# Optimization experiments

Hardware: AMD Instinct MI355X
Metric: run time of the kernel (lower is better)

## Reference

```python
"""One layer of a hybrid decoder trunk with sandwich RMSNorm.

Token-mixing sub-layer: parallel branches with learned gates (Griffin/Hawk style merge).
  h = RMSNorm_pre(x); one combined input projection h @ w_in whose columns are split into
  [RWKV-7 r,k,v + decay / in-context-rate / gate low-rank downs | S5 input u | two per-channel gates].
  Branch A: RWKV-7 time mixing (data-dependent decay, vector-valued delta-rule state).
  Branch B: S5 diagonal complex SSM over channel groups of 16, 64 complex states per group,
            ZOH discretisation, associative scan, Re(C s) + D u, then GELU + sigmoid GLU.
  Each branch -> D_MODEL via its own projection, merged as sigmoid(gA)*A + sigmoid(gB)*B,
  then one output projection; post-RMSNorm output added to the residual.
Channel sub-layer: gated MLP with a causal depthwise conv (width 3) between up-projection and
  activation; sandwich RMSNorm.
Input x: (BATCH, SEQ, D_MODEL) float32; output: (BATCH, SEQ, D_MODEL).
"""
import math
import jax, jax.numpy as jnp
from jax import lax

D_MODEL = 1024
BATCH = 8
SEQ = 4096
DEPTH = 1

RWKV_WIDTH = D_MODEL // 2
RWKV_HEAD = 64
RWKV_HEADS = RWKV_WIDTH // RWKV_HEAD
DECAY_RANK = 64
AAA_RANK = 64
GATE_RANK = 128
RWKV_SPLITS = (RWKV_WIDTH, 2 * RWKV_WIDTH, 3 * RWKV_WIDTH,
               3 * RWKV_WIDTH + DECAY_RANK, 3 * RWKV_WIDTH + DECAY_RANK + AAA_RANK)
N_RWKV_COLS = 3 * RWKV_WIDTH + DECAY_RANK + AAA_RANK + GATE_RANK
LNX_EPS = 64e-5
S5_WIDTH = D_MODEL // 2
S5_GROUP = 16
S5_GROUPS = S5_WIDTH // S5_GROUP
S5_STATE = 64
STEP_MIN = 1e-3
STEP_MAX = 1e-1
N_IN_COLS = N_RWKV_COLS + S5_WIDTH + 2 * D_MODEL
D_FF = 256 * ((8 * D_MODEL // 3 + 255) // 256)
CONV_WIDTH = 3
NORM_EPS = 1e-6


def rms_norm(x, g):
    xf = x.astype(jnp.float32)
    y = xf * lax.rsqrt(jnp.mean(xf * xf, axis=-1, keepdims=True) + NORM_EPS)
    return y.astype(x.dtype) * g


def token_shift(p, mu):
    prev = jnp.pad(p, ((0, 0), (1, 0), (0, 0)))[:, :-1]
    return p + (prev - p) * mu


def wkv7_scan(r, decay, k, v, a_vec, b_vec):
    bsz, _, nh, n = r.shape

    def step(S, inp):
        r_t, w_t, k_t, v_t, a_t, b_t = inp
        sa = jnp.einsum('bhij,bhj->bhi', S, a_t)
        S = (S * w_t[:, :, None, :] + sa[..., None] * b_t[:, :, None, :]
             + v_t[..., None] * k_t[:, :, None, :])
        return S, jnp.einsum('bhij,bhj->bhi', S, r_t)

    xs = tuple(jnp.moveaxis(t, 1, 0) for t in (r, decay, k, v, a_vec, b_vec))
    S0 = jnp.zeros((bsz, nh, n, n), jnp.float32)
    _, ys = lax.scan(step, S0, xs)
    return jnp.moveaxis(ys, 0, 1)


def rwkv7_branch(p, mu, w0, w2, a0, a2, g2, k_k, k_a, r_k, lnx_w, lnx_b):
    dtype = p.dtype
    f32 = jnp.float32
    bsz, L, _ = p.shape
    p = token_shift(p.astype(f32), mu.astype(f32))
    r, k, v, wd, ad, gd = jnp.split(p, RWKV_SPLITS, axis=-1)
    w = -jax.nn.softplus(-(w0 + jnp.tanh(wd) @ w2)) - 0.5
    decay = jnp.exp(-jnp.exp(w))
    a = jax.nn.sigmoid(a0 + ad @ a2)
    g = jax.nn.sigmoid(gd) @ g2
    hs = (bsz, L, RWKV_HEADS, RWKV_HEAD)
    kk = (k * k_k).reshape(hs)
    kk = kk / jnp.maximum(jnp.linalg.norm(kk, axis=-1, keepdims=True), 1e-12)
    k = k * (1.0 + (a - 1.0) * k_a)
    rh, kh, vh = r.reshape(hs), k.reshape(hs), v.reshape(hs)
    ah = a.reshape(hs)
    y = wkv7_scan(rh, decay.reshape(hs), kh, vh, -kk, kk * ah)
    mean = jnp.mean(y, axis=-1, keepdims=True)
    var = jnp.mean(jnp.square(y - mean), axis=-1, keepdims=True)
    y = ((y - mean) * lax.rsqrt(var + LNX_EPS)).reshape(bsz, L, RWKV_WIDTH) * lnx_w + lnx_b
    bonus = jnp.sum(rh * kh * r_k, axis=-1, keepdims=True) * vh
    y = (y + bonus.reshape(bsz, L, RWKV_WIDTH)) * g
    return y.astype(dtype)


def s5_combine(left, right):
    a_i, b_i = left
    a_j, b_j = right
    return a_j * a_i, a_j * b_i + b_j


def s5_branch(u, a_re, a_im, b_re, b_im, c_re, c_im, d, log_step, w_glu, b_glu):
    f32 = jnp.float32
    bsz, L, _ = u.shape
    lam = lax.complex(a_re.astype(f32), a_im.astype(f32))
    dt = jnp.exp(log_step.astype(f32))[:, None]
    a_bar = jnp.exp(lam * dt)
    b_bar = ((a_bar - 1.0) / lam)[..., None] * lax.complex(b_re.astype(f32), b_im.astype(f32))
    c = lax.complex(c_re.astype(f32), c_im.astype(f32))
    ug = u.astype(f32).reshape(bsz, L, S5_GROUPS, S5_GROUP)
    bu = jnp.einsum('gpc,blgc->blgp', b_bar, ug.astype(jnp.complex64))
    a_elems = jnp.broadcast_to(a_bar, (1, L, S5_GROUPS, S5_STATE))
    _, states = lax.associative_scan(s5_combine, (a_elems, bu), axis=1)
    y = jnp.real(jnp.einsum('gcp,blgp->blgc', c, states)) + d.astype(f32).reshape(S5_GROUPS, S5_GROUP) * ug
    y = jax.nn.gelu(y.reshape(bsz, L, S5_WIDTH)).astype(u.dtype)
    return y * jax.nn.sigmoid(y @ w_glu + b_glu)


def conv_ffn(h, w_up, conv_w, conv_b, w_down):
    L = h.shape[1]
    z = h @ w_up
    zp = jnp.pad(z, ((0, 0), (CONV_WIDTH - 1, 0), (0, 0)))
    z = conv_b + sum(conv_w[j] * zp[:, j:j + L] for j in range(CONV_WIDTH))
    gate, val = jnp.split(z, 2, axis=-1)
    return (jax.nn.gelu(gate) * val) @ w_down


def setup_inputs(seed: int = 0) -> dict:
    key = jax.random.key(seed)
    ks = jax.random.split(key, 40)
    f32 = jnp.float32
    Ld, W, G, P, C, F = DEPTH, RWKV_WIDTH, S5_GROUPS, S5_STATE, S5_GROUP, D_FF

    def nrm(k, shape, scale):
        return jax.random.normal(k, shape, f32) * scale

    def gain(k, shape):
        return 1.0 + 0.05 * jax.random.normal(k, shape, f32)

    n = jnp.arange(P, dtype=f32)
    return {
        'x': nrm(ks[0], (BATCH, SEQ, D_MODEL), 1.0),
        'norm_mix_pre': gain(ks[1], (Ld, D_MODEL)),
        'norm_mix_post': gain(ks[2], (Ld, D_MODEL)),
        'norm_ffn_pre': gain(ks[3], (Ld, D_MODEL)),
        'norm_ffn_post': gain(ks[4], (Ld, D_MODEL)),
        'w_in': nrm(ks[5], (Ld, D_MODEL, N_IN_COLS), D_MODEL ** -0.5),
        'b_gate': nrm(ks[6], (Ld, 2 * D_MODEL), 0.02),
        'rwkv_shift_mu': jax.random.uniform(ks[7], (Ld, N_RWKV_COLS), f32, 0.0, 1.0),
        'rwkv_w0': jax.random.uniform(ks[8], (Ld, W), f32, -6.0, -1.0),
        'rwkv_w2': nrm(ks[9], (Ld, DECAY_RANK, W), 0.1 * DECAY_RANK ** -0.5),
        'rwkv_a0': nrm(ks[10], (Ld, W), 0.1),
        'rwkv_a2': nrm(ks[11], (Ld, AAA_RANK, W), 0.1 * AAA_RANK ** -0.5),
        'rwkv_g2': nrm(ks[12], (Ld, GATE_RANK, W), GATE_RANK ** -0.5),
        'rwkv_k_k': 0.85 + 0.05 * jax.random.normal(ks[13], (Ld, W), f32),
        'rwkv_k_a': gain(ks[14], (Ld, W)),
        'rwkv_r_k': nrm(ks[15], (Ld, RWKV_HEADS, RWKV_HEAD), 0.3),
        'rwkv_lnx_w': gain(ks[16], (Ld, W)),
        'rwkv_lnx_b': nrm(ks[17], (Ld, W), 0.02),
        's5_a_re': -0.5 + 0.01 * jax.random.normal(ks[18], (Ld, G, P), f32),
        's5_a_im': math.pi * n + 0.01 * jax.random.normal(ks[19], (Ld, G, P), f32),
        's5_b_re': nrm(ks[20], (Ld, G, P, C), (2 * C) ** -0.5),
        's5_b_im': nrm(ks[21], (Ld, G, P, C), (2 * C) ** -0.5),
        's5_c_re': nrm(ks[22], (Ld, G, C, P), P ** -0.5),
        's5_c_im': nrm(ks[23], (Ld, G, C, P), P ** -0.5),
        's5_d': nrm(ks[24], (Ld, S5_WIDTH), 1.0),
        's5_log_step': jax.random.uniform(ks[25], (Ld, G), f32, math.log(STEP_MIN), math.log(STEP_MAX)),
        's5_w_glu': nrm(ks[26], (Ld, S5_WIDTH, S5_WIDTH), S5_WIDTH ** -0.5),
        's5_b_glu': nrm(ks[27], (Ld, S5_WIDTH), 0.02),
        'w_branch_rwkv': nrm(ks[28], (Ld, W, D_MODEL), W ** -0.5),
        'w_branch_s5': nrm(ks[29], (Ld, S5_WIDTH, D_MODEL), S5_WIDTH ** -0.5),
        'w_out': nrm(ks[30], (Ld, D_MODEL, D_MODEL), D_MODEL ** -0.5),
        'ffn_w_up': nrm(ks[31], (Ld, D_MODEL, 2 * F), D_MODEL ** -0.5),
        'ffn_conv_w': nrm(ks[32], (Ld, CONV_WIDTH, 2 * F), CONV_WIDTH ** -0.5),
        'ffn_conv_b': nrm(ks[33], (Ld, 2 * F), 0.02),
        'ffn_w_down': nrm(ks[34], (Ld, F, D_MODEL), F ** -0.5),
    }


def reference(x, norm_mix_pre, norm_mix_post, norm_ffn_pre, norm_ffn_post, w_in, b_gate,
              rwkv_shift_mu, rwkv_w0, rwkv_w2, rwkv_a0, rwkv_a2, rwkv_g2, rwkv_k_k, rwkv_k_a,
              rwkv_r_k, rwkv_lnx_w, rwkv_lnx_b, s5_a_re, s5_a_im, s5_b_re, s5_b_im, s5_c_re,
              s5_c_im, s5_d, s5_log_step, s5_w_glu, s5_b_glu, w_branch_rwkv, w_branch_s5, w_out,
              ffn_w_up, ffn_conv_w, ffn_conv_b, ffn_w_down):
    for l in range(DEPTH):
        h = rms_norm(x, norm_mix_pre[l])
        proj = h @ w_in[l]
        p_rwkv = proj[..., :N_RWKV_COLS]
        u_s5 = proj[..., N_RWKV_COLS:N_RWKV_COLS + S5_WIDTH]
        gates = jax.nn.sigmoid(proj[..., N_RWKV_COLS + S5_WIDTH:] + b_gate[l])
        g_rwkv, g_s5 = jnp.split(gates, 2, axis=-1)
        o_rwkv = rwkv7_branch(p_rwkv, rwkv_shift_mu[l], rwkv_w0[l], rwkv_w2[l], rwkv_a0[l],
                              rwkv_a2[l], rwkv_g2[l], rwkv_k_k[l], rwkv_k_a[l], rwkv_r_k[l],
                              rwkv_lnx_w[l], rwkv_lnx_b[l]) @ w_branch_rwkv[l]
        o_s5 = s5_branch(u_s5, s5_a_re[l], s5_a_im[l], s5_b_re[l], s5_b_im[l], s5_c_re[l],
                         s5_c_im[l], s5_d[l], s5_log_step[l], s5_w_glu[l], s5_b_glu[l]) @ w_branch_s5[l]
        mixed = (g_rwkv * o_rwkv + g_s5 * o_s5) @ w_out[l]
        x = x + rms_norm(mixed, norm_mix_post[l])
        h = rms_norm(x, norm_ffn_pre[l])
        f = conv_ffn(h, ffn_w_up[l], ffn_conv_w[l], ffn_conv_b[l], ffn_w_down[l])
        x = x + rms_norm(f, norm_ffn_post[l])
    return x
```

## Files before the change

kernel.hip:

```cpp
#include <hip/hip_runtime.h>
#include <cstdio>
#include <cstdint>

#define LAS __attribute__((address_space(3)))
#define GAS __attribute__((address_space(1)))
typedef unsigned short bf16_t;
typedef short bf16x8 __attribute__((ext_vector_type(8)));
typedef float f32x4 __attribute__((ext_vector_type(4)));
typedef float f32x2 __attribute__((ext_vector_type(2)));
typedef unsigned u32x4 __attribute__((ext_vector_type(4)));
typedef unsigned u32x2 __attribute__((ext_vector_type(2)));
typedef GAS unsigned gu32;

constexpr int T = 32768, SEQ = 4096, NB = 8, D = 1024, NIN = 4352, NRW = 1792, RW = 512, FF = 2816, FH = 1408;
constexpr int NHEAD = 8, HD = 64, NCH = 64  , NUNIT = NB * NHEAD * NCH;
constexpr int S5G = 32, S5ROWS = T / 16, UGLD = 384;

constexpr size_t MiB = 1u << 20;
constexpr size_t WS_CTL = 0, CTL_ZERO_BYTES = 1 * MiB;
constexpr size_t WS_WIN = 1 * MiB;
constexpr size_t WS_WUP = WS_WIN + (size_t)NIN * D * 2;
constexpr size_t WS_WDN = WS_WUP + (size_t)2 * FF * D * 2;
constexpr size_t WS_WOUT = WS_WDN + (size_t)D * FF * 2;
constexpr size_t WS_WBRS = WS_WOUT + (size_t)D * D * 2;
constexpr size_t WS_WGLU = WS_WBRS + (size_t)D * D * 2;
constexpr size_t WS_W2T = WS_WGLU + (size_t)RW * RW * 2;
constexpr size_t WS_A2T = WS_W2T + (size_t)RW * 64 * 2;
constexpr size_t WS_G2T = WS_A2T + (size_t)RW * 64 * 2;
constexpr size_t WS_B1A = WS_G2T + (size_t)RW * 128 * 2;
constexpr size_t WS_B1B = WS_B1A + (size_t)S5G * 256 * 256 * 2;
constexpr size_t WS_AL = WS_B1B + (size_t)S5G * 256 * 384 * 2;
constexpr size_t WS_WEND = WS_AL + (size_t)S5G * 64 * 2 * 4;
static_assert(WS_WEND <= 44 * MiB, "weights region");
constexpr size_t WS_XN = 44 * MiB;
constexpr size_t WS_QRT = 44 * MiB, WS_WYT = 76 * MiB;
constexpr size_t WS_MERGED = 44 * MiB, WS_H2 = 44 * MiB, WS_F = 44 * MiB;
constexpr size_t WS_PR = 108 * MiB;
constexpr size_t WS_MIXED = 304 * MiB, WS_STAT1 = 368 * MiB;
constexpr size_t WS_ACT = 108 * MiB;
constexpr size_t WS_STAT2 = 284 * MiB;
constexpr size_t WS_UG = 220 * MiB;
constexpr size_t WS_GATES = 268 * MiB;
constexpr size_t WS_SLOC = 396 * MiB, WS_YSP = 396 * MiB;
constexpr size_t WS_GBUF = 428 * MiB;
constexpr size_t WS_BONUS = 460 * MiB;
constexpr size_t WS_VT = 461 * MiB;
constexpr size_t WS_LRSCR = 493 * MiB;
constexpr size_t WS_Z = 336 * MiB;
constexpr size_t WS_END = 512 * MiB;
constexpr size_t DO_H = 0, DO_GT = 36 * MiB, DO_SST = 96 * MiB, DO_YRS = 0;
constexpr int GLD = 72;

constexpr int CW_BAR = 4096, CW_HF = 32768;
constexpr size_t WS_HZ = 290 * MiB, HZ_BYTES = (size_t)2816 * 4 * 2 * 32 * 8;

constexpr int RING_BYTES = 131072, LDSCTL_OFF = RING_BYTES, MISC_OFF = LDSCTL_OFF + 320, XTRA_OFF = LDSCTL_OFF + 1024, LDS_BYTES = 155648;
constexpr int NWAVES = 8;

#define RLX_AGENT __ATOMIC_RELAXED, __HIP_MEMORY_SCOPE_AGENT
#define LDS_WAIT() asm volatile("s_waitcnt lgkmcnt(0)" ::: "memory")
#define VM_WAIT() asm volatile("s_waitcnt vmcnt(0)" ::: "memory")

typedef __bf16 bf16x2_t __attribute__((ext_vector_type(2)));
__device__ __forceinline__ unsigned cvt_pk_bf16(float lo, float hi) { const f32x2 v = {lo, hi}; return __builtin_bit_cast(unsigned, __builtin_convertvector(v, bf16x2_t)); }
__device__ __forceinline__ float bf_lo(unsigned w) { return __uint_as_float(w << 16); }
__device__ __forceinline__ float bf_hi(unsigned w) { return __uint_as_float(w & 0xffff0000u); }
__device__ __forceinline__ float bf1(bf16_t h) { return __uint_as_float((unsigned)h << 16); }
__device__ __forceinline__ float fexp(float x) { return __builtin_amdgcn_exp2f(x * 1.44269504089f); }
__device__ __forceinline__ float fsigmoid(float x) { return __builtin_amdgcn_rcpf(1.0f + __builtin_amdgcn_exp2f(-1.44269504089f * x)); }
__device__ __forceinline__ float ftanh(float x) { return 1.0f - 2.0f * __builtin_amdgcn_rcpf(1.0f + __builtin_amdgcn_exp2f(2.88539008178f * x)); }
__device__ __forceinline__ float fgelu(float x) { const float u = 0.7978845608f * (x + 0.044715f * x * x * x); return x * fsigmoid(2.0f * u); }
__device__ __forceinline__ void unpack8(u32x4 w, float (&f)[8]) { f[0] = bf_lo(w.x); f[1] = bf_hi(w.x); f[2] = bf_lo(w.y); f[3] = bf_hi(w.y); f[4] = bf_lo(w.z); f[5] = bf_hi(w.z); f[6] = bf_lo(w.w); f[7] = bf_hi(w.w); }
__device__ __forceinline__ u32x4 pack8(const float (&f)[8]) { u32x4 w; w.x = cvt_pk_bf16(f[0], f[1]); w.y = cvt_pk_bf16(f[2], f[3]); w.z = cvt_pk_bf16(f[4], f[5]); w.w = cvt_pk_bf16(f[6], f[7]); return w; }
__device__ __forceinline__ float wave_sum(float v) {
#pragma unroll
    for (int o = 1; o < 64; o <<= 1) v += __shfl_xor(v, o);
    return v;
}

#define XB_TMO      128
#define XB_XCNT(j)  (256  + 64 * (j))
#define XB_XSUB(j)  (1280 + 64 * (j))
#define XB_XGEN(j)  (2304 + 64 * (j))
#define XB_TOP      3328
#define XB_TOPGEN   3392
#define XCD_BAR_WORDS 3456
#define XB_SPIN_CAP (1u << 18)
__device__ __forceinline__ unsigned xb_ld(unsigned* p)              { return __hip_atomic_load(p, __ATOMIC_RELAXED, __HIP_MEMORY_SCOPE_AGENT); }
__device__ __forceinline__ unsigned xb_add(unsigned* p, unsigned v) { return __hip_atomic_fetch_add(p, v, __ATOMIC_RELAXED, __HIP_MEMORY_SCOPE_AGENT); }
__device__ __forceinline__ unsigned xb_xcc_id() { return (unsigned)__builtin_amdgcn_s_getreg((3 << 11) | 20) & 0xFu; }
#define XB_SPIN(cond, bar) do { unsigned _sp = 0; while (cond) { __builtin_amdgcn_s_sleep(1); \
    if ((++_sp & 255u) == 0u) { if (xb_ld(&(bar)[XB_TMO])) break; if (_sp > XB_SPIN_CAP) { atomicAdd(&(bar)[XB_TMO], 1u); break; } } } } while (0)
struct XcdBarrier { unsigned* bar; unsigned x; volatile LAS unsigned* st; };
__device__ __forceinline__ XcdBarrier xcd_barrier_post(unsigned* bar, volatile LAS unsigned* st) {
    XcdBarrier b; b.bar = bar; b.x = xb_xcc_id(); b.st = st;
    if (threadIdx.x == 0) (void)xb_add(&bar[XB_XCNT(b.x)], 1u);
    return b;
}
__device__ __forceinline__ void xcd_barrier_complete(unsigned* bar, unsigned x, unsigned& nloc, unsigned& nx) {
    const unsigned G = gridDim.x * gridDim.y * gridDim.z;
    unsigned sum, cnt, mine, sp = 0u;
    for (;;) {
        sum = 0u; cnt = 0u; mine = 0u;
#pragma unroll
        for (unsigned j = 0; j < 16; ++j) { const unsigned c = xb_ld(&bar[XB_XCNT(j)]); sum += c; cnt += (c > 0u) ? 1u : 0u; mine = (j == x) ? c : mine; }
        if (sum == G) break;
        __builtin_amdgcn_s_sleep(1);
        if ((++sp & 255u) == 0u) { if (xb_ld(&bar[XB_TMO])) break; if (sp > XB_SPIN_CAP) { atomicAdd(&bar[XB_TMO], 1u); break; } }
    }
    nloc = mine > 0u ? mine : 1u; nx = cnt > 0u ? cnt : 1u;
}
__device__ __forceinline__ void xcd_barrier(const XcdBarrier& b) {
    asm volatile("s_waitcnt vmcnt(0)" ::: "memory");
    __syncthreads();
    if (threadIdx.x == 0) {
        unsigned* bar = b.bar;
        __builtin_amdgcn_s_waitcnt(0);
        unsigned nloc = b.st[0], nx = b.st[1];
        if (nloc == 0u) { xcd_barrier_complete(bar, b.x, nloc, nx); b.st[0] = nloc; b.st[1] = nx; }
        const unsigned old = xb_add(&bar[XB_XSUB(b.x)], 1u);
        const unsigned gen = old / nloc;
        if (old + 1u == (gen + 1u) * nloc) {
            __builtin_amdgcn_fence(__ATOMIC_RELEASE, "agent");
            asm volatile("s_waitcnt vmcnt(0)" ::: "memory");
            const unsigned og = xb_add(&bar[XB_TOP], 1u);
            const unsigned tg = og / nx;
            if (og + 1u == (tg + 1u) * nx) xb_add(&bar[XB_TOPGEN], 1u);
            else XB_SPIN(xb_ld(&bar[XB_TOPGEN]) == tg, bar);
            __builtin_amdgcn_fence(__ATOMIC_ACQUIRE, "agent");
            xb_add(&bar[XB_XGEN(b.x)], 1u);
            asm volatile("s_waitcnt vmcnt(0)" ::: "memory");
        } else {
            XB_SPIN(xb_ld(&bar[XB_XGEN(b.x)]) == gen, bar);
            __builtin_amdgcn_fence(__ATOMIC_ACQUIRE, "agent");
            asm volatile("s_waitcnt vmcnt(0)" ::: "memory");
        }
// ... 132 lines not shown
typedef __attribute__((address_space(4))) const cfp_t* InTab;
struct Frame {
    LAS unsigned char* lds;
    volatile LAS unsigned* MISC;
    gu32* ctl;
    int tid, lane, wave, vcu, G;
    unsigned char* ws; unsigned char* dout; unsigned char* ws0; unsigned char* dout0;
    InTab in;
};
enum { I_X = 0, I_NMPRE, I_NMPOST, I_NFPRE, I_NFPOST, I_WIN, I_BGATE, I_MU, I_W0, I_W2, I_A0, I_A2, I_G2, I_KK, I_KA, I_RK, I_LNW, I_LNB,
       I_SARE, I_SAIM, I_SBRE, I_SBIM, I_SCRE, I_SCIM, I_SD, I_SLOG, I_WGLU, I_BGLU, I_WBR, I_WBS, I_WOUT, I_WUP, I_CONVW, I_CONVB, I_WDN };

__device__ __forceinline__ void p0_transpose_item(const float* W, int ldw, int k0, int src0, bf16_t* WT, int ldt, int drow0, int koff, const float* kscale, LAS float* scr, int lane) {
    const int q = lane & 7, rb = lane >> 3;
    f32x4 v[8]; float sc[8];
#pragma unroll
    for (int i = 0; i < 8; ++i) { const int kk = 8 * i + rb; v[i] = __builtin_nontemporal_load((const f32x4*)(W + (size_t)(k0 + kk) * ldw + src0 + 4 * q)); sc[i] = kscale ? kscale[k0 + kk] : 1.0f; }
#pragma unroll
    for (int i = 0; i < 8; ++i) { const int kk = 8 * i + rb; LAS float* d = scr + kk * 33 + 4 * q; d[0] = v[i].x * sc[i]; d[1] = v[i].y * sc[i]; d[2] = v[i].z * sc[i]; d[3] = v[i].w * sc[i]; }
    LDS_WAIT(); asm volatile("" ::: "memory");
    const int c = lane & 7;
#pragma unroll
    for (int j = 0; j < 4; ++j) { const int n = (lane >> 3) + 8 * j; const LAS float* s = scr + (8 * c) * 33 + n;
        u32x4 o; o.x = cvt_pk_bf16(s[0 * 33], s[1 * 33]); o.y = cvt_pk_bf16(s[2 * 33], s[3 * 33]); o.z = cvt_pk_bf16(s[4 * 33], s[5 * 33]); o.w = cvt_pk_bf16(s[6 * 33], s[7 * 33]);
        *(GAS u32x4*)(WT + (size_t)(drow0 + n) * ldt + koff + k0 + 8 * c) = o; }
    LDS_WAIT(); asm volatile("" ::: "memory");
}
struct TrMat { int in_idx, K, N, ldt, koff, kind; size_t dst; int scale_idx; };
__device__ __forceinline__ void p0_do_matrix(Frame& F, const TrMat& mtx, int r, LAS float* scr) {
    const int nblk = mtx.N / 32, kb = r / nblk, nb = r % nblk;
    int src0 = 32 * nb;
    if (mtx.kind == 1) {
        const int pn = (32 * nb) >> 8, within = (32 * nb) & 255;
        src0 = (within < 128 ? 0 : FF - 128) + 128 * pn + within;
    }
    p0_transpose_item(F.in[mtx.in_idx], mtx.N, 64 * kb, src0, (bf16_t*)(F.ws + mtx.dst), mtx.ldt, 32 * nb, mtx.koff, mtx.scale_idx >= 0 ? F.in[mtx.scale_idx] : nullptr, scr, F.lane);
}
__device__ __forceinline__ void p0_s5_group(Frame& F, int g) {
    LAS float* pwr = (LAS float*)(F.lds);
    LAS float* pwi = pwr + 17 * 64;
    LAS float* bbr = pwi + 17 * 64;
    LAS float* bbi = bbr + 1024;
    LAS float* cre = bbi + 1024;
    LAS float* cim = cre + 1024;
    LAS float* kk = cim + 1024;
    const float dt = expf(F.in[I_SLOG][g]);
    for (int idx = F.tid; idx < 17 * 64; idx += 512) { const int k = idx >> 6, p = idx & 63;
        const float are = F.in[I_SARE][g * 64 + p], aim = F.in[I_SAIM][g * 64 + p];
        const float mag = expf((float)k * are * dt); float sn, cs; sincosf((float)k * aim * dt, &sn, &cs);
        pwr[idx] = mag * cs; pwi[idx] = mag * sn; }
    for (int idx = F.tid; idx < 1024; idx += 512) { cre[idx] = F.in[I_SCRE][g * 1024 + idx]; cim[idx] = F.in[I_SCIM][g * 1024 + idx]; }
    __syncthreads();
    for (int idx = F.tid; idx < 1024; idx += 512) { const int p = idx >> 4;
        const float are = F.in[I_SARE][g * 64 + p], aim = F.in[I_SAIM][g * 64 + p];
        const float nr = pwr[64 + p] - 1.0f, ni = pwi[64 + p];
        const float den = 1.0f / (are * are + aim * aim);
        const float qr = (nr * are + ni * aim) * den, qi = (ni * are - nr * aim) * den;
        const float br = F.in[I_SBRE][g * 1024 + idx], bi = F.in[I_SBIM][g * 1024 + idx];
        bbr[idx] = qr * br - qi * bi; bbi[idx] = qr * bi + qi * br; }
    __syncthreads();
    {
        const int kc = F.tid & 255, ph = F.tid >> 8, k = kc >> 4, c = kc & 15; float s[16];
#pragma unroll
        for (int e = 0; e < 16; ++e) s[e] = 0.f;
        for (int p = 32 * ph; p < 32 * ph + 32; ++p) { const float cr_ = cre[c * 64 + p], ci_ = cim[c * 64 + p], pr_ = pwr[k * 64 + p], pi_ = pwi[k * 64 + p];
            const float xr = cr_ * pr_ - ci_ * pi_, xi = cr_ * pi_ + ci_ * pr_;
#pragma unroll
            for (int e4 = 0; e4 < 4; ++e4) { const f32x4 br = *(LAS const f32x4*)(bbr + p * 16 + 4 * e4), bi = *(LAS const f32x4*)(bbi + p * 16 + 4 * e4);
#pragma unroll
                for (int e = 0; e < 4; ++e) s[4 * e4 + e] += xr * br[e] - xi * bi[e]; } }
        LAS float* part = kk + 4096;
        if (ph == 1) {
#pragma unroll
            for (int e4 = 0; e4 < 4; ++e4) *(LAS f32x4*)(part + kc * 16 + 4 * e4) = (f32x4){s[4 * e4], s[4 * e4 + 1], s[4 * e4 + 2], s[4 * e4 + 3]}; }
        __syncthreads();
        if (ph == 0) {
#pragma unroll
            for (int e4 = 0; e4 < 4; ++e4) { const f32x4 o = *(LAS const f32x4*)(part + kc * 16 + 4 * e4);
#pragma unroll
                for (int e = 0; e < 4; ++e) { float v = s[4 * e4 + e] + o[e]; if (k == 0 && c == 4 * e4 + e) v += F.in[I_SD][g * 16 + c]; kk[kc * 16 + 4 * e4 + e] = v; } } }
    }
    __syncthreads();
    bf16_t* B1b = (bf16_t*)(F.ws + WS_B1B) + (size_t)g * 256 * 384;
    for (int idx = F.tid; idx < 256 * 192; idx += 512) { const int n = idx / 192, k2 = (idx % 192) * 2; const int t = n >> 4, c = n & 15; float v[2];
#pragma unroll
        for (int e = 0; e < 2; ++e) { const int kx = k2 + e;
            if (kx < 256) { const int tau = kx >> 4, cp = kx & 15; v[e] = (t >= tau) ? kk[(t - tau) * 256 + c * 16 + cp] : 0.f; }
            else { const int si = kx - 256, p = si >> 1; const float xr = cre[c * 64 + p] * pwr[(t + 1) * 64 + p] - cim[c * 64 + p] * pwi[(t + 1) * 64 + p], xi = cre[c * 64 + p] * pwi[(t + 1) * 64 + p] + cim[c * 64 + p] * pwr[(t + 1) * 64 + p];
                v[e] = (si & 1) ? -xi : xr; } }
        *(unsigned*)(B1b + (size_t)n * 384 + k2) = cvt_pk_bf16(v[0], v[1]); }
    bf16_t* B1a = (bf16_t*)(F.ws + WS_B1A) + (size_t)g * 256 * 256;
    for (int idx = F.tid; idx < 256 * 128; idx += 512) { const int n = idx >> 7, k2 = (idx & 127) * 2; float v[2] = {0.f, 0.f};
        if (n < 128) { const int p = n >> 1;
#pragma unroll
            for (int e = 0; e < 2; ++e) { const int kx = k2 + e, tau = kx >> 4, cp = kx & 15; const float pr_ = pwr[(15 - tau) * 64 + p], pi_ = pwi[(15 - tau) * 64 + p];
                const float xr = pr_ * bbr[p * 16 + cp] - pi_ * bbi[p * 16 + cp], xi = pr_ * bbi[p * 16 + cp] + pi_ * bbr[p * 16 + cp]; v[e] = (n & 1) ? xi : xr; } }
        *(unsigned*)(B1a + (size_t)n * 256 + k2) = cvt_pk_bf16(v[0], v[1]); }
    float* aL = (float*)(F.ws + WS_AL) + g * 128;
    if (F.tid < 64) { aL[2 * F.tid] = pwr[16 * 64 + F.tid]; aL[2 * F.tid + 1] = pwi[16 * 64 + F.tid]; }
    __syncthreads();
}
__device__ __forceinline__ void p0_prologue(Frame& F) {
    if (F.vcu < S5G) p0_s5_group(F, F.vcu);
    if (F.vcu < S5G && F.G > S5G) return;
    LAS float* scr = (LAS float*)(F.lds + F.wave * 16384);
    const int gw = (F.G > S5G ? F.vcu - S5G : F.vcu) * NWAVES + F.wave, NGW = (F.G > S5G ? F.G - S5G : F.G) * NWAVES;
    int base = 0;
#define DO_MAT(in_idx, K_, N_, ldt_, koff_, kind_, dst_, sc_) do { const TrMat mtx{in_idx, K_, N_, ldt_, koff_, kind_, dst_, sc_}; const int items = ((K_) / 64) * ((N_) / 32); \
        for (int it = gw; it < base + items; it += NGW) { if (it >= base) p0_do_matrix(F, mtx, it - base, scr); } base += items; } while (0)
    DO_MAT(I_WIN, D, NIN, D, 0, 0, WS_WIN, I_NMPRE); DO_MAT(I_WUP, D, 2 * FF, D, 0, 1, WS_WUP, I_NFPRE); DO_MAT(I_WDN, FF, D, FF, 0, 0, WS_WDN, -1); DO_MAT(I_WOUT, D, D, D, 0, 0, WS_WOUT, -1);
    DO_MAT(I_WBR, RW, D, D, 0, 0, WS_WBRS, -1); DO_MAT(I_WBS, RW, D, D, RW, 0, WS_WBRS, -1); DO_MAT(I_WGLU, RW, RW, RW, 0, 0, WS_WGLU, -1);
    DO_MAT(I_W2, 64, RW, 64, 0, 0, WS_W2T, -1); DO_MAT(I_A2, 64, RW, 64, 0, 0, WS_A2T, -1); DO_MAT(I_G2, 128, RW, 128, 0, 0, WS_G2T, -1);
#undef DO_MAT
    if (F.vcu >= S5G || F.G <= S5G) {
        bf16_t* XN = (bf16_t*)(F.ws + WS_XN);
        const int gw2 = gw, NGW2 = NGW;
        for (int m = gw2; m < T; m += 2 * NGW2) {
            const int m1 = (m + NGW2 < T) ? m + NGW2 : m;
            const GAS f32x4* xr0 = (const GAS f32x4*)(F.in[I_X] + (size_t)m * D) + F.lane; const GAS f32x4* xr1 = (const GAS f32x4*)(F.in[I_X] + (size_t)m1 * D) + F.lane;
            f32x4 v0[4], v1[4]; float s0 = 0.f, s1 = 0.f;
#pragma unroll
            for (int j = 0; j < 4; ++j) { v0[j] = __builtin_nontemporal_load((const f32x4*)(xr0 + 64 * j)); v1[j] = __builtin_nontemporal_load((const f32x4*)(xr1 + 64 * j)); }
#pragma unroll
            for (int j = 0; j < 4; ++j) { s0 += (v0[j].x * v0[j].x + v0[j].y * v0[j].y) + (v0[j].z * v0[j].z + v0[j].w * v0[j].w); s1 += (v1[j].x * v1[j].x + v1[j].y * v1[j].y) + (v1[j].z * v1[j].z + v1[j].w * v1[j].w); }
            const float r0 = 1.0f / sqrtf(wave_sum(s0) * (1.f / D) + 1e-6f), r1 = 1.0f / sqrtf(wave_sum(s1) * (1.f / D) + 1e-6f);
            GAS u32x2* o0 = (GAS u32x2*)(XN + (size_t)m * D) + F.lane; GAS u32x2* o1 = (GAS u32x2*)(XN + (size_t)m1 * D) + F.lane;
#pragma unroll
            for (int j = 0; j < 4; ++j) { u32x2 w; w.x = cvt_pk_bf16(v0[j].x * r0, v0[j].y * r0); w.y = cvt_pk_bf16(v0[j].z * r0, v0[j].w * r0); o0[64 * j] = w;
                u32x2 w1; w1.x = cvt_pk_bf16(v1[j].x * r1, v1[j].y * r1); w1.y = cvt_pk_bf16(v1[j].z * r1, v1[j].w * r1); o1[64 * j] = w1; }
        }
    }
}

struct EpiInProj {
    static constexpr bool PERM = true, HAS_MID = false;
    bf16_t* PR; bf16_t* UG; bf16_t* GT; const float* bg; int mid_t;
    __device__ __forceinline__ void mid(f32x4 (&)[2][2][4][2], const pg8::Unit&, int, int, int, int) const {}
    __device__ __forceinline__ void operator()(const f32x4 (&acc)[2][2][4][2], const pg8::Unit& u, int wr, int wc, int fr, int fq) const {
        f32x4 b0[2], b1[2];
        if (u.pn >= 9) {
#pragma unroll
            for (int bj = 0; bj < 2; ++bj) { const int gc = (u.pn - 9) * 256 + bj * 128 + wc * 32 + 8 * fq; b0[bj] = *(const f32x4*)(bg + gc); b1[bj] = *(const f32x4*)(bg + gc + 4); } }
#pragma unroll
        for (int ai = 0; ai < 2; ++ai)
#pragma unroll
            for (int m = 0; m < 4; ++m) { const int row = u.pm * 256 + ai * 128 + wr * 64 + m * 16 + fr;
#pragma unroll
                for (int bj = 0; bj < 2; ++bj) { const int cl = bj * 128 + wc * 32 + 8 * fq; const f32x4 v0 = acc[ai][bj][m][0], v1 = acc[ai][bj][m][1]; u32x4 w;
                    if (u.pn < 7) { w.x = cvt_pk_bf16(v0[0], v0[1]); w.y = cvt_pk_bf16(v0[2], v0[3]); w.z = cvt_pk_bf16(v1[0], v1[1]); w.w = cvt_pk_bf16(v1[2], v1[3]);
                        *(u32x4*)(PR + (size_t)row * NRW + u.pn * 256 + cl) = w; }
                    else if (u.pn < 9) { const int cr = (u.pn - 7) * 256 + cl, g = cr >> 4, c0 = cr & 15;
                        w.x = cvt_pk_bf16(v0[0], v0[1]); w.y = cvt_pk_bf16(v0[2], v0[3]); w.z = cvt_pk_bf16(v1[0], v1[1]); w.w = cvt_pk_bf16(v1[2], v1[3]);
                        *(u32x4*)(UG + ((size_t)g * S5ROWS + (row >> 4)) * UGLD + (row & 15) * 16 + c0) = w; }
                    else { const int gc = (u.pn - 9) * 256 + cl;
                        w.x = cvt_pk_bf16(fsigmoid(v0[0] + b0[bj][0]), fsigmoid(v0[1] + b0[bj][1])); w.y = cvt_pk_bf16(fsigmoid(v0[2] + b0[bj][2]), fsigmoid(v0[3] + b0[bj][3]));
                        w.z = cvt_pk_bf16(fsigmoid(v1[0] + b1[bj][0]), fsigmoid(v1[1] + b1[bj][1])); w.w = cvt_pk_bf16(fsigmoid(v1[2] + b1[bj][2]), fsigmoid(v1[3] + b1[bj][3]));
                        __builtin_nontemporal_store(w, (u32x4*)(GT + (size_t)row * 2048 + gc)); } }
                __builtin_amdgcn_sched_barrier(0); }
    }
};
struct FS5Out {
    static constexpr bool PIN = true;
    bf16_t* YSP;
    __device__ __forceinline__ void operator()(const pg8::Unit& u, int r, int cl, f32x4 v0, f32x4 v1) const {
        const int crow = u.pm * 256 + r; u32x4 w;
        w.x = cvt_pk_bf16(fgelu(v0[0]), fgelu(v0[1])); w.y = cvt_pk_bf16(fgelu(v0[2]), fgelu(v0[3])); w.z = cvt_pk_bf16(fgelu(v1[0]), fgelu(v1[1])); w.w = cvt_pk_bf16(fgelu(v1[2]), fgelu(v1[3]));
        *(u32x4*)(YSP + ((size_t)u.pn * S5ROWS + crow) * 256 + cl) = w;
    }
};
struct EpiGlu {
    static constexpr bool PERM = true, HAS_MID = false;
    const bf16_t* YSP; bf16_t* YS; const float* bglu; int mid_t;
    __device__ __forceinline__ void mid(f32x4 (&)[2][2][4][2], const pg8::Unit&, int, int, int, int) const {}
    __device__ __forceinline__ void operator()(const f32x4 (&acc)[2][2][4][2], const pg8::Unit& u, int wr, int wc, int fr, int fq) const {
        u32x4 yv[2][4][2]; f32x4 b0[2], b1[2];
#pragma unroll
        for (int bj = 0; bj < 2; ++bj) { const int col = u.pn * 256 + bj * 128 + wc * 32 + 8 * fq; b0[bj] = *(const f32x4*)(bglu + col); b1[bj] = *(const f32x4*)(bglu + col + 4); }
#pragma unroll
        for (int ai = 0; ai < 2; ++ai)
#pragma unroll
            for (int m = 0; m < 4; ++m)
#pragma unroll
                for (int bj = 0; bj < 2; ++bj) { const int row = u.pm * 256 + ai * 128 + wr * 64 + m * 16 + fr, col = u.pn * 256 + bj * 128 + wc * 32 + 8 * fq;
                    yv[ai][m][bj] = __builtin_nontemporal_load((const u32x4*)(YSP + ((size_t)(col >> 4) * S5ROWS + (row >> 4)) * 256 + (row & 15) * 16 + (col & 15))); }
#pragma unroll
        for (int ai = 0; ai < 2; ++ai)
#pragma unroll
            for (int m = 0; m < 4; ++m) {
#pragma unroll
                for (int bj = 0; bj < 2; ++bj) { const int row = u.pm * 256 + ai * 128 + wr * 64 + m * 16 + fr, col = u.pn * 256 + bj * 128 + wc * 32 + 8 * fq; float y[8]; unpack8(yv[ai][m][bj], y);
                    const f32x4 v0 = acc[ai][bj][m][0], v1 = acc[ai][bj][m][1]; u32x4 w;
                    w.x = cvt_pk_bf16(y[0] * fsigmoid(v0[0] + b0[bj][0]), y[1] * fsigmoid(v0[1] + b0[bj][1])); w.y = cvt_pk_bf16(y[2] * fsigmoid(v0[2] + b0[bj][2]), y[3] * fsigmoid(v0[3] + b0[bj][3]));
                    w.z = cvt_pk_bf16(y[4] * fsigmoid(v1[0] + b1[bj][0]), y[5] * fsigmoid(v1[1] + b1[bj][1])); w.w = cvt_pk_bf16(y[6] * fsigmoid(v1[2] + b1[bj][2]), y[7] * fsigmoid(v1[3] + b1[bj][3]));
                    *(u32x4*)(YS + (size_t)row * D + RW + col) = w; }
                __builtin_amdgcn_sched_barrier(0); }
    }
};
struct FStore {
    static constexpr bool PIN = false;
    bf16_t* O; int ldc;
    __device__ __forceinline__ void operator()(const pg8::Unit& u, int r, int cl, f32x4 v0, f32x4 v1) const {
        u32x4 w; w.x = cvt_pk_bf16(v0[0], v0[1]); w.y = cvt_pk_bf16(v0[2], v0[3]); w.z = cvt_pk_bf16(v1[0], v1[1]); w.w = cvt_pk_bf16(v1[2], v1[3]);
        *(u32x4*)(O + (size_t)(u.pm * 256 + r) * ldc + u.pn * 256 + cl) = w;
    }
};
struct EpiMergeA {
    static constexpr bool PERM = true, HAS_MID = false;
    const bf16_t* GT; bf16_t* O; int mid_t;
    __device__ __forceinline__ void mid(f32x4 (&)[2][2][4][2], const pg8::Unit&, int, int, int, int) const {}
    __device__ __forceinline__ void operator()(const f32x4 (&acc)[2][2][4][2], const pg8::Unit& u, int wr, int wc, int fr, int fq) const {
        u32x4 gv[2][4][2];
#pragma unroll
// ... 673 lines not shown
        for (int q = 0; q < 2; ++q) {
            const float rstd1 = __builtin_amdgcn_rsqf(wave_sum(st[q]) * (1.f / D) + 1e-6f);
            f32x4 v[4]; float s = 0.f;
#pragma unroll
            for (int j = 0; j < 4; ++j) { const int col = 256 * j + 4 * lane;
                v[j].x = xv[q][j].x + bf_lo(mw[q][j].x) * rstd1 * gp[j].x; v[j].y = xv[q][j].y + bf_hi(mw[q][j].x) * rstd1 * gp[j].y; v[j].z = xv[q][j].z + bf_lo(mw[q][j].y) * rstd1 * gp[j].z; v[j].w = xv[q][j].w + bf_hi(mw[q][j].y) * rstd1 * gp[j].w;
                s += (v[j].x * v[j].x + v[j].y * v[j].y) + (v[j].z * v[j].z + v[j].w * v[j].w);
                }
            const float rstd2 = __builtin_amdgcn_rsqf(wave_sum(s) * (1.f / D) + 1e-6f);
#pragma unroll
            for (int j = 0; j < 4; ++j) { u32x2 w; w.x = cvt_pk_bf16(v[j].x * rstd2, v[j].y * rstd2); w.y = cvt_pk_bf16(v[j].z * rstd2, v[j].w * rstd2); *(u32x2*)(H2 + (size_t)mm[q] * D + 256 * j + 4 * lane) = w; }
        }
    }
}
__device__ __forceinline__ void p12_rows(Frame& F) {
    const int gw = F.vcu * NWAVES + F.wave, NGW = F.G * NWAVES, lane = F.lane;
    const bf16_t* FB = (const bf16_t*)(F.ws + WS_F); const bf16_t* MX = (const bf16_t*)(F.ws + WS_MIXED);
    const float* ST1 = (const float*)(F.ws + WS_STAT1); const float* ST2 = (const float*)(F.ws + WS_STAT2); float* OUT = (float*)F.dout;
    f32x4 gp[4], gq[4];
#pragma unroll
    for (int j = 0; j < 4; ++j) { gp[j] = *(const f32x4*)(F.in[I_NMPOST] + 256 * j + 4 * lane); gq[j] = *(const f32x4*)(F.in[I_NFPOST] + 256 * j + 4 * lane); }
    for (int m0 = gw; m0 < T; m0 += 2 * NGW) {
        int mm[2] = {m0, (m0 + NGW < T) ? m0 + NGW : m0};
        f32x4 xv[2][4]; u32x2 mw[2][4], fw[2][4]; float s1[2], s2[2];
#pragma unroll
        for (int q = 0; q < 2; ++q) { s1[q] = (lane < 16) ? ST1[(size_t)mm[q] * 16 + lane] : 0.f; s2[q] = (lane < 16) ? ST2[(size_t)mm[q] * 16 + lane] : 0.f;
#pragma unroll
            for (int j = 0; j < 4; ++j) { const int col = 256 * j + 4 * lane; xv[q][j] = __builtin_nontemporal_load((const f32x4*)(F.in[I_X] + (size_t)mm[q] * D + col));
                mw[q][j] = __builtin_nontemporal_load((const u32x2*)(MX + (size_t)mm[q] * D + col)); fw[q][j] = __builtin_nontemporal_load((const u32x2*)(FB + (size_t)mm[q] * D + col)); } }
#pragma unroll
        for (int q = 0; q < 2; ++q) {
            const float rstd1 = __builtin_amdgcn_rsqf(wave_sum(s1[q]) * (1.f / D) + 1e-6f), rstd3 = __builtin_amdgcn_rsqf(wave_sum(s2[q]) * (1.f / D) + 1e-6f);
#pragma unroll
            for (int j = 0; j < 4; ++j) { const int col = 256 * j + 4 * lane; f32x4 o;
                o.x = xv[q][j].x + bf_lo(mw[q][j].x) * rstd1 * gp[j].x; o.y = xv[q][j].y + bf_hi(mw[q][j].x) * rstd1 * gp[j].y; o.z = xv[q][j].z + bf_lo(mw[q][j].y) * rstd1 * gp[j].z; o.w = xv[q][j].w + bf_hi(mw[q][j].y) * rstd1 * gp[j].w;
                o.x += bf_lo(fw[q][j].x) * rstd3 * gq[j].x; o.y += bf_hi(fw[q][j].x) * rstd3 * gq[j].y; o.z += bf_lo(fw[q][j].y) * rstd3 * gq[j].z; o.w += bf_hi(fw[q][j].y) * rstd3 * gq[j].w;
                __builtin_nontemporal_store(o, (f32x4*)(OUT + (size_t)mm[q] * D + col)); }
        }
    }
}

#ifndef MK_PER_PHASE
#define MK_PER_PHASE 0
#endif
constexpr int NPHASE = 12;
struct Args { const float* in[35]; float* out; unsigned char* ws; int ph_lo, ph_hi; };
static_assert(sizeof(Args) == 35 * 8 + 8 + 8 + 8, "Args has no padding");

__device__ __forceinline__ bool phase_begin(Frame& F) { unsigned long long z = 0; asm volatile("" : "+s"(z), "+v"(F.tid)); F.ws = F.ws0 + z; F.dout = F.dout0 + z;     F.lane = F.tid & 63; F.wave = __builtin_amdgcn_readfirstlane(F.tid >> 6); return true; }
__global__ void __launch_bounds__(NWAVES * 64, 2) fwd_kernel(Args args) {
    extern __shared__ __attribute__((aligned(16))) unsigned char lds_raw[];
    Frame F;
    F.lds = (LAS unsigned char*)lds_raw;
    F.MISC = (volatile LAS unsigned*)(F.lds + MISC_OFF);
    F.tid = threadIdx.x; F.lane = F.tid & 63; F.wave = __builtin_amdgcn_readfirstlane(F.tid >> 6);
    F.G = gridDim.x; { const int bx = blockIdx.x; F.vcu = (F.G % 8 == 0) ? (bx % 8) * (F.G / 8) + bx / 8 : bx; }
    F.ws0 = args.ws; F.dout0 = (unsigned char*)args.out; F.ws = F.ws0; F.dout = F.dout0; F.ctl = (gu32*)(args.ws + WS_CTL);
    F.in = (InTab)__builtin_amdgcn_kernarg_segment_ptr();
    for (int u = F.tid; u < (LDS_BYTES - LDSCTL_OFF) / 4; u += NWAVES * 64) ((LAS unsigned*)(F.lds + LDSCTL_OFF))[u] = 0u;
    __syncthreads();
    XcdBarrier bar; bar.bar = (unsigned*)(F.ctl + CW_BAR); bar.x = 0; bar.st = nullptr;
    if (!MK_PER_PHASE) bar = xcd_barrier_post((unsigned*)(F.ctl + CW_BAR), F.MISC + 8);
    const int lo = args.ph_lo, hi = args.ph_hi;
#ifndef PHMASK
#define PHMASK 0xffffffffu
#endif
#define IN(k) (((PHMASK >> (k)) & 1u) && lo <= (k) && (k) < hi && phase_begin(F))
#ifndef REPMASK
#define REPMASK 0u
#endif
#define REPS(k) ((((REPMASK) >> (k)) & 1u) ? 2 : 1)
#define PH(k) for (int rep_ = 0; rep_ < REPS(k); ++rep_, (rep_ < REPS(k) ? xcd_barrier(bar) : (void)0))
#define INQ(k) (lo <= (k) && (k) < hi)
#define SEAM(k) do { if (INQ(k) && INQ((k) + 1)) xcd_barrier(bar); } while (0)
#define WSB(off) ((bf16_t*)(F.ws + (off)))
    const int bx = (int)blockIdx.x;

    PH(0) if (IN(0)) { p0_prologue(F); }
    SEAM(0);
    PH(1) if (IN(1)) {
        pg8::Gemm g{D, D, D, 0}; pg8::StaticOrder S; S.init(WSB(WS_XN), WSB(WS_WIN), D, D, T, NIN, F.G, bx);
        EpiInProj E{WSB(WS_PR), WSB(WS_UG), WSB(WS_GATES), F.in[I_BGATE], 0};
        pg8::gemm_phase<EpiInProj, pg8::StaticOrder, true>(F.lds, g, S, E, F.tid);
    }
    SEAM(1);
    PH(2) if (IN(2)) {
        PrePf pf;
        if (F.vcu < NB * NCH) { rwkv_pre_fetch(F, (((F.vcu >> 6) * NHEAD) << 6) + (F.vcu & 63), true, pf, F.tid); rwkv_pre_put_w(F.lds, pf, F.tid); }
        {
            LAS f32x4* TB = (LAS f32x4*)(F.lds + XTRA_OFF + 4096);
            if (F.tid < NRW / 4) TB[F.tid] = ((const f32x4*)F.in[I_MU])[F.tid];
            const int pq = F.tid >> 7, pi = F.tid & 127;
            const float* psrc = pq == 0 ? F.in[I_W0] : pq == 1 ? F.in[I_A0] : pq == 2 ? F.in[I_KK] : F.in[I_KA];
            TB[NRW / 4 + F.tid] = ((const f32x4*)psrc)[pi];
            if (F.tid < 128) TB[NRW / 4 + 512 + F.tid] = ((const f32x4*)F.in[I_RK])[F.tid];
            BAR_LDS();
        }
        for (int pc = F.vcu; pc < NB * NCH; pc += F.G) {
#pragma unroll 1
            for (int hh = 0; hh < NHEAD; ++hh) { const int bq = pc >> 6, cq = pc & 63, u = ((bq * NHEAD + hh) << 6) + cq;
                const int un = (hh < NHEAD - 1) ? u + 64 : ((pc + F.G < NB * NCH) ? ((((pc + F.G) >> 6) * NHEAD) << 6) + ((pc + F.G) & 63) : NUNIT);
                rwkv_pre_unit(F, u, un, hh == 0, hh == NHEAD - 1, pf); } }
        BAR_LDS();
        pg8::Gemm g{256, UGLD, 256, 0}; S5Order S{WSB(WS_UG), WSB(WS_B1A), 256, F.G, bx};
        EpiSloc E{(float*)(F.ws + WS_SLOC), 0};
        pg8::gemm_phase<EpiSloc, S5Order, true>(F.lds, g, S, E, F.tid);
    }
    SEAM(2);
    PH(3) if (IN(3)) {
        for (int gb = F.vcu; gb < S5G * NB; gb += F.G) s5_scan_block(F, gb);
        for (int it = F.vcu; it < NB * NHEAD * 4; it += F.G) rwkv_scan_block(F, it);
    }
    SEAM(3);
    PH(4) if (IN(4)) {
        rwkv_out_units(F);
        VM_WAIT(); __syncthreads();
        pg8::Gemm g{384, UGLD, 384, 0}; S5Order S{WSB(WS_UG), WSB(WS_B1B), 384, F.G, bx};
        pg8::EpiGen8<FS5Out> E{FS5Out{WSB(WS_YSP)}, 0};
        pg8::gemm_phase<pg8::EpiGen8<FS5Out>, S5Order, true>(F.lds, g, S, E, F.tid);
    }
    SEAM(4);
    PH(5) if (IN(5)) {
        pg8::Gemm g{RW, RW, RW, 1}; pg8::StaticOrder S; S.init(WSB(WS_YSP), WSB(WS_WGLU), RW, RW, T, RW, F.G, bx); S.tstepA = (size_t)16 * 256 * 2;
        EpiGlu E{WSB(WS_YSP), (bf16_t*)(F.dout + DO_YRS), F.in[I_BGLU], 0};
        pg8::gemm_phase<EpiGlu, pg8::StaticOrder, true>(F.lds, g, S, E, F.tid);
    }
    SEAM(5);
    PH(6) if (IN(6)) {
        pg8::Gemm g{RW, D, D, 0};
        { pg8::StaticOrder S; S.init((const bf16_t*)(F.dout + DO_YRS), WSB(WS_WBRS), D, D, T, D, F.G, bx);
          EpiMergeA E{WSB(WS_GATES), WSB(WS_MERGED), 0};
          pg8::gemm_phase<EpiMergeA, pg8::StaticOrder, true>(F.lds, g, S, E, F.tid); }
        { pg8::StaticOrder S; S.init((const bf16_t*)(F.dout + DO_YRS) + RW, WSB(WS_WBRS) + RW, D, D, T, D, F.G, bx);
          EpiMergeB E{WSB(WS_GATES), WSB(WS_MERGED), 0};
          pg8::gemm_phase<EpiMergeB, pg8::StaticOrder, true>(F.lds, g, S, E, F.tid); }
    }
    SEAM(6);
    PH(7) if (IN(7)) {
        pg8::Gemm g{D, D, D, 0}; pg8::StaticOrder S; S.init(WSB(WS_MERGED), WSB(WS_WOUT), D, D, T, D, F.G, bx);
        EpiRowStat E{WSB(WS_MIXED), (float*)(F.ws + WS_STAT1), 0};
        pg8::gemm_phase<EpiRowStat, pg8::StaticOrder, false>(F.lds, g, S, E, F.tid);
    }
    SEAM(7);
    PH(8) if (IN(8)) { p8_rows(F);
        for (size_t i = (size_t)bx * 512 + F.tid; i < HZ_BYTES / 16; i += (size_t)F.G * 512) ((u32x4*)(F.ws + WS_HZ))[i] = (u32x4){0u, 0u, 0u, 0u}; }
    SEAM(8);
    PH(9) if (IN(9)) {
        pg8::Gemm g{D, D, D, 0}; UpOrder S{WSB(WS_H2), WSB(WS_WUP), F.G, bx};
        EpiConvAct E{WSB(WS_ACT), F.in[I_CONVW], F.in[I_CONVB], (LAS unsigned*)(F.lds + XTRA_OFF), (unsigned long long*)(F.ws + WS_HZ), (unsigned*)(F.ctl + 2), 0};
        pg8::gemm_phase<EpiConvAct, UpOrder, true>(F.lds, g, S, E, F.tid);
    }
    SEAM(9);
    PH(10) if (IN(10)) {
        pg8::Gemm g{FF, FF, FF, 0}; pg8::StaticOrder S; S.init(WSB(WS_ACT), WSB(WS_WDN), FF, FF, T, D, F.G, bx);
        EpiRowStat E{WSB(WS_F), (float*)(F.ws + WS_STAT2), 0};
        pg8::gemm_phase<EpiRowStat, pg8::StaticOrder, false>(F.lds, g, S, E, F.tid);
    }
    SEAM(10);
    if (IN(11)) p12_rows(F);
#undef IN
#undef INQ
#undef SEAM
#undef WSB
}

extern "C" void kernel_launch(void* const* d_in, const int* in_sizes, int n_in, void* d_out, int out_size, void* d_ws, size_t ws_size, hipStream_t stream) {
// ... 25 lines not shown
```

Measured before the change: 1.466 ms.

## Defer late weight transposes into in-proj phase tail and rebalance prologue work

Only the in-projection and low-rank weight transposes stay in the prologue. The remaining weight transposes (FFN up/down, out, branch, GLU) move to the tail of the in-projection GEMM phase, where blocks that get no work in the final GEMM wave run them. The RMSNorm of x now processes four rows per wave, and half of it goes to the S5 workgroups once they finish their group setup. The S5 B-matrix construction loops are vectorised to write 8 bf16 values at a time. The aim is to shorten the prologue critical path and fill idle tail time, at the cost of more complex work partitioning and possible contention in the GEMM phase.

After: 1.457 ms. About the same (-0.6%).

```diff
diff --git a/kernel.hip b/kernel.hip
--- a/kernel.hip
+++ b/kernel.hip
@@ -51,7 +51,7 @@
 constexpr size_t DO_H = 0, DO_GT = 36 * MiB, DO_SST = 96 * MiB, DO_YRS = 0;
 constexpr int GLD = 72;
 
-constexpr int CW_BAR = 4096, CW_HF = 32768;
+constexpr int CW_BAR = 4096, CW_HF = 32768, CW_XNQ = 64;
 constexpr size_t WS_HZ = 290 * MiB, HZ_BYTES = (size_t)2816 * 4 * 2 * 32 * 8;
 
 constexpr int RING_BYTES = 131072, LDSCTL_OFF = RING_BYTES, MISC_OFF = LDSCTL_OFF + 320, XTRA_OFF = LDSCTL_OFF + 1024, LDS_BYTES = 155648;
@@ -350,52 +350,72 @@
     }
     __syncthreads();
     bf16_t* B1b = (bf16_t*)(F.ws + WS_B1B) + (size_t)g * 256 * 384;
-    for (int idx = F.tid; idx < 256 * 192; idx += 512) { const int n = idx / 192, k2 = (idx % 192) * 2; const int t = n >> 4, c = n & 15; float v[2];
-#pragma unroll
-        for (int e = 0; e < 2; ++e) { const int kx = k2 + e;
-            if (kx < 256) { const int tau = kx >> 4, cp = kx & 15; v[e] = (t >= tau) ? kk[(t - tau) * 256 + c * 16 + cp] : 0.f; }
-            else { const int si = kx - 256, p = si >> 1; const float xr = cre[c * 64 + p] * pwr[(t + 1) * 64 + p] - cim[c * 64 + p] * pwi[(t + 1) * 64 + p], xi = cre[c * 64 + p] * pwi[(t + 1) * 64 + p] + cim[c * 64 + p] * pwr[(t + 1) * 64 + p];
-                v[e] = (si & 1) ? -xi : xr; } }
-        *(unsigned*)(B1b + (size_t)n * 384 + k2) = cvt_pk_bf16(v[0], v[1]); }
+    for (int idx = F.tid; idx < 256 * 48; idx += 512) { const int n = idx / 48, j = idx - n * 48, t = n >> 4, c = n & 15; float v[8];
+        if (j < 32) { const int tau = j >> 1, cp0 = (j & 1) * 8; const int ko = (t >= tau ? t - tau : 0) * 256 + c * 16 + cp0; const float m = (t >= tau) ? 1.f : 0.f;
+            const f32x4 a0 = *(LAS const f32x4*)(kk + ko), a1 = *(LAS const f32x4*)(kk + ko + 4);
+#pragma unroll
+            for (int e = 0; e < 4; ++e) { v[e] = a0[e] * m; v[4 + e] = a1[e] * m; } }
+        else { const int p0 = (j - 32) * 4; const f32x4 cr4 = *(LAS const f32x4*)(cre + c * 64 + p0), ci4 = *(LAS const f32x4*)(cim + c * 64 + p0), pr4 = *(LAS const f32x4*)(pwr + (t + 1) * 64 + p0), pi4 = *(LAS const f32x4*)(pwi + (t + 1) * 64 + p0);
+#pragma unroll
+            for (int q = 0; q < 4; ++q) { v[2 * q] = cr4[q] * pr4[q] - ci4[q] * pi4[q]; v[2 * q + 1] = -(cr4[q] * pi4[q] + ci4[q] * pr4[q]); } }
+        *(u32x4*)(B1b + (size_t)n * 384 + 8 * j) = pack8(v); }
     bf16_t* B1a = (bf16_t*)(F.ws + WS_B1A) + (size_t)g * 256 * 256;
-    for (int idx = F.tid; idx < 256 * 128; idx += 512) { const int n = idx >> 7, k2 = (idx & 127) * 2; float v[2] = {0.f, 0.f};
-        if (n < 128) { const int p = n >> 1;
-#pragma unroll
-            for (int e = 0; e < 2; ++e) { const int kx = k2 + e, tau = kx >> 4, cp = kx & 15; const float pr_ = pwr[(15 - tau) * 64 + p], pi_ = pwi[(15 - tau) * 64 + p];
-                const float xr = pr_ * bbr[p * 16 + cp] - pi_ * bbi[p * 16 + cp], xi = pr_ * bbi[p * 16 + cp] + pi_ * bbr[p * 16 + cp]; v[e] = (n & 1) ? xi : xr; } }
-        *(unsigned*)(B1a + (size_t)n * 256 + k2) = cvt_pk_bf16(v[0], v[1]); }
+    for (int idx = F.tid; idx < 256 * 32; idx += 512) { const int n = idx >> 5, j = idx & 31; float v[8];
+#pragma unroll
+        for (int e = 0; e < 8; ++e) v[e] = 0.f;
+        if (n < 128) { const int p = n >> 1, tau = j >> 1, cp0 = (j & 1) * 8; const float pr_ = pwr[(15 - tau) * 64 + p], pi_ = pwi[(15 - tau) * 64 + p];
+            const f32x4 r0 = *(LAS const f32x4*)(bbr + p * 16 + cp0), r1 = *(LAS const f32x4*)(bbr + p * 16 + cp0 + 4), i0 = *(LAS const f32x4*)(bbi + p * 16 + cp0), i1 = *(LAS const f32x4*)(bbi + p * 16 + cp0 + 4);
+#pragma unroll
+            for (int e = 0; e < 8; ++e) { const float br = e < 4 ? r0[e & 3] : r1[e & 3], bi = e < 4 ? i0[e & 3] : i1[e & 3]; v[e] = (n & 1) ? (pr_ * bi + pi_ * br) : (pr_ * br - pi_ * bi); } }
+        *(u32x4*)(B1a + (size_t)n * 256 + 8 * j) = pack8(v); }
     float* aL = (float*)(F.ws + WS_AL) + g * 128;
     if (F.tid < 64) { aL[2 * F.tid] = pwr[16 * 64 + F.tid]; aL[2 * F.tid + 1] = pwi[16 * 64 + F.tid]; }
     __syncthreads();
 }
-__device__ __forceinline__ void p0_prologue(Frame& F) {
-    if (F.vcu < S5G) p0_s5_group(F, F.vcu);
-    if (F.vcu < S5G && F.G > S5G) return;
-    LAS float* scr = (LAS float*)(F.lds + F.wave * 16384);
-    const int gw = (F.G > S5G ? F.vcu - S5G : F.vcu) * NWAVES + F.wave, NGW = (F.G > S5G ? F.G - S5G : F.G) * NWAVES;
-    int base = 0;
 #define DO_MAT(in_idx, K_, N_, ldt_, koff_, kind_, dst_, sc_) do { const TrMat mtx{in_idx, K_, N_, ldt_, koff_, kind_, dst_, sc_}; const int items = ((K_) / 64) * ((N_) / 32); \
         for (int it = gw; it < base + items; it += NGW) { if (it >= base) p0_do_matrix(F, mtx, it - base, scr); } base += items; } while (0)
-    DO_MAT(I_WIN, D, NIN, D, 0, 0, WS_WIN, I_NMPRE); DO_MAT(I_WUP, D, 2 * FF, D, 0, 1, WS_WUP, I_NFPRE); DO_MAT(I_WDN, FF, D, FF, 0, 0, WS_WDN, -1); DO_MAT(I_WOUT, D, D, D, 0, 0, WS_WOUT, -1);
+__device__ __forceinline__ void p0_late_mats(Frame& F, int gw, int NGW) {
+    LAS float* scr = (LAS float*)(F.lds + F.wave * 16384);
+    int base = 0;
+    DO_MAT(I_WUP, D, 2 * FF, D, 0, 1, WS_WUP, I_NFPRE); DO_MAT(I_WDN, FF, D, FF, 0, 0, WS_WDN, -1); DO_MAT(I_WOUT, D, D, D, 0, 0, WS_WOUT, -1);
     DO_MAT(I_WBR, RW, D, D, 0, 0, WS_WBRS, -1); DO_MAT(I_WBS, RW, D, D, RW, 0, WS_WBRS, -1); DO_MAT(I_WGLU, RW, RW, RW, 0, 0, WS_WGLU, -1);
-    DO_MAT(I_W2, 64, RW, 64, 0, 0, WS_W2T, -1); DO_MAT(I_A2, 64, RW, 64, 0, 0, WS_A2T, -1); DO_MAT(I_G2, 128, RW, 128, 0, 0, WS_G2T, -1);
-#undef DO_MAT
-    if (F.vcu >= S5G || F.G <= S5G) {
+}
+__device__ __forceinline__ void p0_prologue(Frame& F) {
+    const bool s5wg = F.vcu < S5G && F.G > S5G;
+    if (F.vcu < S5G) p0_s5_group(F, F.vcu);
+    if (!s5wg) {
+        LAS float* scr = (LAS float*)(F.lds + F.wave * 16384);
+        const int gw = (F.G > S5G ? F.vcu - S5G : F.vcu) * NWAVES + F.wave, NGW = (F.G > S5G ? F.G - S5G : F.G) * NWAVES;
+        int base = 0;
+        DO_MAT(I_WIN, D, NIN, D, 0, 0, WS_WIN, I_NMPRE);
+        DO_MAT(I_W2, 64, RW, 64, 0, 0, WS_W2T, -1); DO_MAT(I_A2, 64, RW, 64, 0, 0, WS_A2T, -1); DO_MAT(I_G2, 128, RW, 128, 0, 0, WS_G2T, -1);
+    }
+    {
         bf16_t* XN = (bf16_t*)(F.ws + WS_XN);
-        const int gw2 = gw, NGW2 = NGW;
-        for (int m = gw2; m < T; m += 2 * NGW2) {
-            const int m1 = (m + NGW2 < T) ? m + NGW2 : m;
-            const GAS f32x4* xr0 = (const GAS f32x4*)(F.in[I_X] + (size_t)m * D) + F.lane; const GAS f32x4* xr1 = (const GAS f32x4*)(F.in[I_X] + (size_t)m1 * D) + F.lane;
-            f32x4 v0[4], v1[4]; float s0 = 0.f, s1 = 0.f;
-#pragma unroll
-            for (int j = 0; j < 4; ++j) { v0[j] = __builtin_nontemporal_load((const f32x4*)(xr0 + 64 * j)); v1[j] = __builtin_nontemporal_load((const f32x4*)(xr1 + 64 * j)); }
-#pragma unroll
-            for (int j = 0; j < 4; ++j) { s0 += (v0[j].x * v0[j].x + v0[j].y * v0[j].y) + (v0[j].z * v0[j].z + v0[j].w * v0[j].w); s1 += (v1[j].x * v1[j].x + v1[j].y * v1[j].y) + (v1[j].z * v1[j].z + v1[j].w * v1[j].w); }
-            const float r0 = 1.0f / sqrtf(wave_sum(s0) * (1.f / D) + 1e-6f), r1 = 1.0f / sqrtf(wave_sum(s1) * (1.f / D) + 1e-6f);
-            GAS u32x2* o0 = (GAS u32x2*)(XN + (size_t)m * D) + F.lane; GAS u32x2* o1 = (GAS u32x2*)(XN + (size_t)m1 * D) + F.lane;
-#pragma unroll
-            for (int j = 0; j < 4; ++j) { u32x2 w; w.x = cvt_pk_bf16(v0[j].x * r0, v0[j].y * r0); w.y = cvt_pk_bf16(v0[j].z * r0, v0[j].w * r0); o0[64 * j] = w;
-                u32x2 w1; w1.x = cvt_pk_bf16(v1[j].x * r1, v1[j].y * r1); w1.y = cvt_pk_bf16(v1[j].z * r1, v1[j].w * r1); o1[64 * j] = w1; }
+        const int nch = T / 4, split = (F.G > S5G) ? nch / 2 : 0;
+#pragma unroll 1
+        for (int pass = 0; pass < 2; ++pass) {
+            if (pass == 0 && (s5wg || split == 0)) continue;
+            const int lo = pass == 0 ? 0 : split, hi = pass == 0 ? split : nch;
+            const int gw = (pass == 0 ? F.vcu - S5G : F.vcu) * NWAVES + F.wave, NGW = (pass == 0 ? F.G - S5G : F.G) * NWAVES;
+#pragma unroll 1
+            for (int ch = lo + gw; ch < hi; ch += NGW) {
+                const int m = 4 * ch;
+                f32x4 v[4][4]; float s[4];
+#pragma unroll
+                for (int q = 0; q < 4; ++q) { const GAS f32x4* xr = (const GAS f32x4*)(F.in[I_X] + (size_t)(m + q) * D) + F.lane;
+#pragma unroll
+                    for (int j = 0; j < 4; ++j) v[q][j] = __builtin_nontemporal_load((const f32x4*)(xr + 64 * j)); }
+#pragma unroll
+                for (int q = 0; q < 4; ++q) { s[q] = 0.f;
+#pragma unroll
+                    for (int j = 0; j < 4; ++j) s[q] += (v[q][j].x * v[q][j].x + v[q][j].y * v[q][j].y) + (v[q][j].z * v[q][j].z + v[q][j].w * v[q][j].w); }
+#pragma unroll
+                for (int q = 0; q < 4; ++q) { const float r = 1.0f / sqrtf(wave_sum(s[q]) * (1.f / D) + 1e-6f);
+                    GAS u32x2* o = (GAS u32x2*)(XN + (size_t)(m + q) * D) + F.lane;
+#pragma unroll
+                    for (int j = 0; j < 4; ++j) { u32x2 w; w.x = cvt_pk_bf16(v[q][j].x * r, v[q][j].y * r); w.y = cvt_pk_bf16(v[q][j].z * r, v[q][j].w * r); o[64 * j] = w; } }
+            }
         }
     }
 }
@@ -1235,6 +1255,8 @@
         pg8::Gemm g{D, D, D, 0}; pg8::StaticOrder S; S.init(WSB(WS_XN), WSB(WS_WIN), D, D, T, NIN, F.G, bx);
         EpiInProj E{WSB(WS_PR), WSB(WS_UG), WSB(WS_GATES), F.in[I_BGATE], 0};
         pg8::gemm_phase<EpiInProj, pg8::StaticOrder, true>(F.lds, g, S, E, F.tid);
+        { const int rem = ((T / 256) * (NIN / 256)) % F.G;
+          if (rem == 0) p0_late_mats(F, bx * NWAVES + F.wave, F.G * NWAVES); else if (bx >= rem) p0_late_mats(F, (bx - rem) * NWAVES + F.wave, (F.G - rem) * NWAVES); }
     }
     SEAM(1);
     PH(2) if (IN(2)) {
```
